# Optimization experiments

Measured on AMD Instinct MI355X. Metric: run time of the kernel, lower is better.

## Reference

```python
"""Hybrid bidirectional encoder layer (parallel gated branches), applied to two request batches with shared weights.

Inputs:  x_prompt (BATCH, SEQ, D_MODEL), x_sample (DEC_BATCH, DEC_SEQ, D_MODEL), per-layer weights stacked on a leading DEPTH axis,
         one T5 relative-position bias table (T5_BUCKETS, H_B) shared by all layers.
Outputs: (y_prompt (BATCH, SEQ, D_MODEL), y_sample (DEC_BATCH, DEC_SEQ, D_MODEL)).

Per layer: h = RMSNorm(x); one combined input projection h @ w_in is partitioned into
  branch A: 2-D neighbourhood attention (q,k,v) + SiLU gate path z_a
  branch B: windowed grouped-query attention with sink logit + T5 bias (q,k,v) + SiLU gate path z_b
  merge gates g_a, g_b (per channel, D_MODEL wide)
Each branch output is multiplied by silu(z), projected to D_MODEL, the two are merged as
sigmoid(g_a)*A + sigmoid(g_b)*B, and one output projection w_out writes back to the residual stream.
"""
import math
import jax, jax.numpy as jnp
from jax import lax
import numpy as np

D_MODEL = 1024
BATCH = 8
SEQ = 4096
DEPTH = 1
DEC_BATCH = 8
DEC_SEQ = 8192

HEAD_DIM = 64
H_A = 8
H_B = 8
KVH_B = 2
G_B = H_B // KVH_B
W_A = H_A * HEAD_DIM
W_B = H_B * HEAD_DIM
W_KV_B = KVH_B * HEAD_DIM
GRID_W = 64
NA_ROWS = 8
NA_COLS = 16
WINDOW = 128
BLOCK = 128
T5_BUCKETS = 32
T5_MAX_DIST = 128
EPS = 1e-6
SPLITS = (W_A, W_A, W_A, W_A, W_B, W_KV_B, W_KV_B, W_B, D_MODEL, D_MODEL)
D_IN = sum(SPLITS)


def rmsnorm(x, g):
    xf = x.astype(jnp.float32)
    y = xf * lax.rsqrt(jnp.mean(xf * xf, axis=-1, keepdims=True) + EPS)
    return (y * g.astype(jnp.float32)).astype(x.dtype)


def t5_bucket(rel):
    """Bidirectional T5 bucket of relative position rel = key_pos - query_pos."""
    half = T5_BUCKETS // 2
    max_exact = half // 2
    n = jnp.abs(rel)
    large = max_exact + (jnp.log(jnp.maximum(n, 1).astype(jnp.float32) / max_exact)
                         / math.log(T5_MAX_DIST / max_exact) * (half - max_exact)).astype(jnp.int32)
    large = jnp.minimum(large, half - 1)
    return jnp.where(rel > 0, half, 0) + jnp.where(n < max_exact, n, large)


def neighbourhood_attention(q, k, v, rpb):
    """2-D neighbourhood attention on the (ROWS, GRID_W) token grid.
    q, k, v: (B, L, H_A, HEAD_DIM) (already QK-normed); rpb: (H_A, 2*NA_ROWS-1, 2*NA_COLS-1).
    Each query attends to the kr x NA_COLS clamped window of grid neighbours. Returns (B, L, W_A)."""
    B, L, H, dh = q.shape
    rows = L // GRID_W
    kr = min(NA_ROWS, rows)
    qg = q.reshape(B, rows, GRID_W, H, dh)
    kg = k.reshape(B, rows, GRID_W, H, dh)
    vg = v.reshape(B, rows, GRID_W, H, dh)
    col = np.arange(GRID_W)
    cs = np.clip(col - NA_COLS // 2, 0, GRID_W - NA_COLS)
    cidx = cs[:, None] + np.arange(NA_COLS)[None, :]
    dc_idx = (cidx - col[:, None]) + (NA_COLS - 1)
    scale = 1.0 / math.sqrt(dh)

    def row_step(args):
        r, q_r = args
        rs = jnp.clip(r - kr // 2, 0, rows - kr)
        k_rows = lax.dynamic_slice_in_dim(kg, rs, kr, axis=1)
        v_rows = lax.dynamic_slice_in_dim(vg, rs, kr, axis=1)
        k_n = k_rows[:, :, cidx]
        v_n = v_rows[:, :, cidx]
        dr_idx = rs + jnp.arange(kr) - r + (NA_ROWS - 1)
        bias = rpb[:, dr_idx[None, :, None], dc_idx[:, None, :]]
        s = jnp.einsum('bqhd,brqchd->bhqrc', q_r, k_n).astype(jnp.float32) * scale
        s = s + bias[None].astype(jnp.float32)
        p = jax.nn.softmax(s.reshape(B, H, GRID_W, kr * NA_COLS), axis=-1)
        p = p.reshape(B, H, GRID_W, kr, NA_COLS).astype(v.dtype)
        return jnp.einsum('bhqrc,brqchd->bqhd', p, v_n)

    q_rows = jnp.moveaxis(qg, 1, 0)
    out = lax.map(row_step, (jnp.arange(rows), q_rows))
    return jnp.moveaxis(out, 0, 1).reshape(B, L, H * dh)


def window_gqa_attention(q, k, v, t5_table, sink):
    """Bidirectional windowed GQA (|i-j| <= WINDOW) in banded blocks, T5 bias, per-head sink logit.
    q: (B, L, H_B, dh), k, v: (B, L, KVH_B, dh); t5_table: (T5_BUCKETS, H_B); sink: (H_B,). Returns (B, L, W_B)."""
    B, L, H, dh = q.shape
    nb = L // BLOCK
    pad = ((0, 0), (BLOCK, BLOCK), (0, 0), (0, 0))
    kp = jnp.pad(k, pad).reshape(B, nb + 2, BLOCK, KVH_B, dh)
    vp = jnp.pad(v, pad).reshape(B, nb + 2, BLOCK, KVH_B, dh)
    kb = jnp.concatenate([kp[:, :-2], kp[:, 1:-1], kp[:, 2:]], axis=2)
    vb = jnp.concatenate([vp[:, :-2], vp[:, 1:-1], vp[:, 2:]], axis=2)
    qb = q.reshape(B, nb, BLOCK, KVH_B, G_B, dh)
    scale = 1.0 / math.sqrt(dh)
    s = jnp.einsum('bnqkgd,bnskd->bnkgqs', qb, kb).astype(jnp.float32) * scale
    sidx = jnp.arange(3 * BLOCK)
    rel = sidx[None, :] - BLOCK - jnp.arange(BLOCK)[:, None]
    key_pos = jnp.arange(nb)[:, None] * BLOCK + sidx[None, :] - BLOCK
    mask = (jnp.abs(rel) <= WINDOW)[None] & ((key_pos >= 0) & (key_pos < L))[:, None, :]
    bias = jnp.transpose(t5_table[t5_bucket(rel)], (2, 0, 1)).reshape(KVH_B, G_B, BLOCK, 3 * BLOCK)
    s = s + bias[None, None].astype(jnp.float32)
    s = jnp.where(mask[None, :, None, None], s, jnp.float32(-1e30))
    sink_l = jnp.broadcast_to(sink.astype(jnp.float32).reshape(1, 1, KVH_B, G_B, 1, 1),
                              s.shape[:-1] + (1,))
    p = jax.nn.softmax(jnp.concatenate([s, sink_l], axis=-1), axis=-1)[..., :-1].astype(v.dtype)
    o = jnp.einsum('bnkgqs,bnskd->bnqkgd', p, vb)
    return o.reshape(B, L, H * dh)


def encoder_layer(x, norm_g, w_in, qn_a, kn_a, rpb_a, qn_b, kn_b, sink_b, w_o_a, w_o_b, w_out, t5_table):
    B, L, D = x.shape
    h = rmsnorm(x, norm_g)
    proj = h @ w_in
    qa, ka, va, za, qb, kb, vb, zb, ga, gb = jnp.split(proj, np.cumsum(SPLITS)[:-1], axis=-1)
    qa = rmsnorm(qa.reshape(B, L, H_A, HEAD_DIM), qn_a)
    ka = rmsnorm(ka.reshape(B, L, H_A, HEAD_DIM), kn_a)
    va = va.reshape(B, L, H_A, HEAD_DIM)
    oa = neighbourhood_attention(qa, ka, va, rpb_a) * jax.nn.silu(za)
    oa = oa @ w_o_a
    qb = rmsnorm(qb.reshape(B, L, H_B, HEAD_DIM), qn_b)
    kb = rmsnorm(kb.reshape(B, L, KVH_B, HEAD_DIM), kn_b)
    vb = vb.reshape(B, L, KVH_B, HEAD_DIM)
    ob = window_gqa_attention(qb, kb, vb, t5_table, sink_b) * jax.nn.silu(zb)
    ob = ob @ w_o_b
    merged = jax.nn.sigmoid(ga) * oa + jax.nn.sigmoid(gb) * ob
    return x + merged @ w_out


def setup_inputs(seed: int = 0) -> dict:
    key = jax.random.key(seed)
    ks = jax.random.split(key, 16)
    f32 = jnp.float32
    nrm = lambda k, shape, s: jax.random.normal(k, shape, f32) * s
    return {
        "x_prompt": nrm(ks[0], (BATCH, SEQ, D_MODEL), 1.0),
        "x_sample": nrm(ks[1], (DEC_BATCH, DEC_SEQ, D_MODEL), 1.0),
        "norm_g": 1.0 + nrm(ks[2], (DEPTH, D_MODEL), 0.02),
        "w_in": nrm(ks[3], (DEPTH, D_MODEL, D_IN), D_MODEL ** -0.5),
        "qn_a": 1.0 + nrm(ks[4], (DEPTH, HEAD_DIM), 0.02),
        "kn_a": 1.0 + nrm(ks[5], (DEPTH, HEAD_DIM), 0.02),
        "rpb_a": nrm(ks[6], (DEPTH, H_A, 2 * NA_ROWS - 1, 2 * NA_COLS - 1), 0.1),
        "qn_b": 1.0 + nrm(ks[7], (DEPTH, HEAD_DIM), 0.02),
        "kn_b": 1.0 + nrm(ks[8], (DEPTH, HEAD_DIM), 0.02),
        "sink_b": nrm(ks[9], (DEPTH, H_B), 0.5),
        "w_o_a": nrm(ks[10], (DEPTH, W_A, D_MODEL), W_A ** -0.5),
        "w_o_b": nrm(ks[11], (DEPTH, W_B, D_MODEL), W_B ** -0.5),
        "w_out": nrm(ks[12], (DEPTH, D_MODEL, D_MODEL), D_MODEL ** -0.5),
        "t5_table": nrm(ks[13], (T5_BUCKETS, H_B), 0.1),
    }


def reference(x_prompt, x_sample, norm_g, w_in, qn_a, kn_a, rpb_a, qn_b, kn_b, sink_b,
              w_o_a, w_o_b, w_out, t5_table):
    y_prompt = x_prompt
    y_sample = x_sample
    for l in range(DEPTH):
        params = (norm_g[l], w_in[l], qn_a[l], kn_a[l], rpb_a[l], qn_b[l], kn_b[l], sink_b[l],
                  w_o_a[l], w_o_b[l], w_out[l], t5_table)
        y_prompt = encoder_layer(y_prompt, *params)
        y_sample = encoder_layer(y_sample, *params)
    return (y_prompt, y_sample)
```

## Files before the change

### kernel.hip

```cpp
#include <hip/hip_runtime.h>
#include <cstdio>
#include <cstdint>
namespace pg8 {
#define PG8_LAS __attribute__((address_space(3)))
typedef unsigned short bf16_t;
typedef short bf16x8 __attribute__((ext_vector_type(8)));
typedef float f32x4 __attribute__((ext_vector_type(4)));
typedef unsigned u32x4 __attribute__((ext_vector_type(4)));
typedef int i32x4 __attribute__((ext_vector_type(4)));
constexpr int BM = 256, BK = 64, HALF = 128, HTB = HALF * BK * 2  , STAGE_BYTES = 8 * HTB, NXCD = 8, WGM = 8;

__host__ __device__ __forceinline__ int lds_byte(int r, int c) { const int st = (r >> 4) * 2 + (c >> 5), rr = r & 15, cc = c & 31, ob = rr * 64 + cc * 2; return st * 1024 + (ob ^ (((ob >> 9) & 1) << 5)); }
__host__ __device__ __forceinline__ void stage_rc(int b, int& R, int& C) { const int st = b / 1024, sb = b % 1024, swz = sb ^ (((sb >> 9) & 1) << 5); R = (st >> 1) * 16 + swz / 64; C = (st & 1) * 32 + (swz % 64) / 2; }
__host__ __device__ __forceinline__ int perm32(int rho) { const int n = rho >> 4, i = rho & 15; return 8 * (i >> 2) + 4 * n + (i & 3); }

struct Unit { int pm, pn, kh; };
struct Gemm { const bf16_t* A; const bf16_t* Bt; int lda, ldb, K; };

struct StaticOrder {
    int nM, nN, nwg, G, c, ks;
    __host__ __device__ void init(int M, int N, int G_, int c_, int ks_ = 1) { nM = M / BM; nN = N / BM; nwg = nM * nN; G = G_; c = c_; ks = ks_; }
    __host__ __device__ bool next(int i, Unit& u) const {
        const int it = (ks == 2) ? (i >> 1) : i; u.kh = (ks == 2) ? (i & 1) : 0;
        const long L = (long)it * G + c; if (L >= nwg) return false;
        int wgid = (int)L; { const int q = nwg / NXCD, r = nwg % NXCD, xcd = wgid % NXCD, off = wgid / NXCD; wgid = (xcd < r ? xcd * (q + 1) : r * (q + 1) + (xcd - r) * q) + off; }
        const int nig = WGM * nN, gid = wgid / nig, fm = gid * WGM, gsz = (nM - fm) < WGM ? (nM - fm) : WGM;
        u.pm = fm + ((wgid % nig) % gsz); u.pn = (wgid % nig) / gsz; return true;
    }
    __device__ __forceinline__ void a_ready(const Unit&) const {}
    __device__ __forceinline__ void done(const Unit&) const {}
};

__device__ __forceinline__ unsigned cvt_pk_bf16(float lo, float hi) { unsigned r; asm volatile("v_cvt_pk_bf16_f32 %0, %1, %2" : "=v"(r) : "v"(lo), "v"(hi)); return r; }
__device__ __forceinline__ float bf_lo(unsigned w) { return __uint_as_float(w << 16); }
__device__ __forceinline__ float bf_hi(unsigned w) { return __uint_as_float(w & 0xffff0000u); }
__device__ __forceinline__ float sigmoidf_(float v) { return __builtin_amdgcn_rcpf(1.0f + __builtin_amdgcn_exp2f(-1.4426950408889634f * v)); }

constexpr float C2 = 0.125f * 1.4426950408889634f;
constexpr float LOG2E = 1.4426950408889634f;

__device__ __forceinline__ void swap8(u32x4& a, u32x4& b, bool up) {
    const u32x4 send = up ? a : b; u32x4 recv;
#pragma unroll
    for (int k = 0; k < 4; ++k) recv[k] = (unsigned)__builtin_amdgcn_mov_dpp((int)send[k], 0x128, 0xf, 0xf, false);
    const u32x4 first = up ? recv : a, second = up ? b : recv; a = first; b = second;
}
__device__ __forceinline__ void swap8f(f32x4& a, f32x4& b, bool up) { u32x4 x = __builtin_bit_cast(u32x4, a), y = __builtin_bit_cast(u32x4, b); swap8(x, y, up); a = __builtin_bit_cast(f32x4, x); b = __builtin_bit_cast(f32x4, y); }

__device__ __forceinline__ void proj_rows(f32x4 (&v)[2][2], bool norm, float sc, const f32x4 (&wv)[2][2], bf16_t* rowp, size_t ld, bool up) {
    if (norm) {
        float ss = 0.f;
#pragma unroll
        for (int bj = 0; bj < 2; ++bj)
#pragma unroll
            for (int n = 0; n < 2; ++n) { const f32x4 x = v[bj][n]; ss += (x[0] * x[0] + x[1] * x[1]) + (x[2] * x[2] + x[3] * x[3]); }
        ss += __shfl_xor(ss, 16); ss += __shfl_xor(ss, 32);
// ... 8 lines not shown
    o1.x = cvt_pk_bf16(v[1][0][0], v[1][0][1]); o1.y = cvt_pk_bf16(v[1][0][2], v[1][0][3]); o1.z = cvt_pk_bf16(v[1][1][0], v[1][1][1]); o1.w = cvt_pk_bf16(v[1][1][2], v[1][1][3]);
    swap8(o0, o1, up);
    __builtin_nontemporal_store(o0, (u32x4*)rowp); __builtin_nontemporal_store(o1, (u32x4*)(rowp + (size_t)8 * ld));
}
struct EpiProjI8 {
    static constexpr bool PERM = true, AFTER_DRAIN = false;
    bf16_t *QA, *KA, *VA, *ZA, *QB, *KVB, *ZB; unsigned char* G8; const PG8_LAS float* wL; const float* rowscale; const PG8_LAS float* csL; PG8_LAS float* rsL;
    struct Pre {};
    __device__ __forceinline__ void preload(Pre&, const Unit& u, int wr, int wc, int fr, int fq) const {
        if (wr == 0 && wc == 0) __builtin_amdgcn_global_load_lds((const unsigned*)(rowscale + u.pm * BM + (fq * 16 + fr) * 4), (PG8_LAS unsigned*)rsL, 16, 0, 0);
    }
    __device__ __forceinline__ static float sum_fq(float x) {
        { auto rr = __builtin_amdgcn_permlane16_swap(__float_as_uint(x), __float_as_uint(x), false, false); x = __uint_as_float(rr[0]) + __uint_as_float(rr[1]); }
        { auto rr = __builtin_amdgcn_permlane32_swap(__float_as_uint(x), __float_as_uint(x), false, false); x = __uint_as_float(rr[0]) + __uint_as_float(rr[1]); }
        return x;
    }
    __device__ __forceinline__ void operator()(const f32x4 (&acc)[2][2][4][2], const Unit& u, int wr, int wc, int fr, int fq, const Pre&) const {
        const int pn = u.pn;
        const bool up = (fr & 8) != 0;
        float rs[8];
#pragma unroll
        for (int g = 0; g < 8; ++g) rs[g] = rsL[(g >> 2) * HALF + wr * 64 + (g & 3) * 16 + fr];
        f32x4 csv[2][2];
#pragma unroll
        for (int bj = 0; bj < 2; ++bj)
#pragma unroll
            for (int n = 0; n < 2; ++n) csv[bj][n] = *(const PG8_LAS f32x4*)(csL + pn * BM + wc * 64 + 32 * bj + 8 * fq + 4 * n);
        if (pn >= 13) {
            unsigned char* gp = G8 + (size_t)(u.pm * 8 + (pn - 13)) * 65536 + (size_t)(((wr * 4 + wc) * 64) + fq * 16 + fr) * 16;
#pragma unroll
            for (int bj = 0; bj < 2; ++bj)
#pragma unroll
                for (int n = 0; n < 2; ++n) csv[bj][n] = csv[bj][n] * -LOG2E;
#pragma unroll
            for (int g = 0; g < 8; ++g) {
                const float rsc = rs[g];
                u32x4 o;
#pragma unroll
                for (int bj = 0; bj < 2; ++bj)
#pragma unroll
                    for (int n = 0; n < 2; ++n) {
                        f32x4 x = __builtin_convertvector(__builtin_bit_cast(i32x4, acc[g >> 2][bj][g & 3][n]), f32x4) * (csv[bj][n] * rsc);
#pragma unroll
                        for (int i = 0; i < 4; ++i) x[i] = __builtin_amdgcn_exp2f(x[i]);
                        x = x + 1.0f;
#pragma unroll
                        for (int i = 0; i < 4; ++i) x[i] = __builtin_amdgcn_rcpf(x[i]);
                        x = x * 255.0f + 0.5f;
                        o[bj * 2 + n] = (unsigned)x[0] | ((unsigned)x[1] << 8) | ((unsigned)x[2] << 16) | ((unsigned)x[3] << 24); }
                __builtin_nontemporal_store(o, (u32x4*)(gp + g * 8192));
            }
            return;
        }
        bf16_t* base; int ld = 512, coff; int w = 64; bool norm = false; float sc = 1.0f;
        if (pn < 2)        { base = QA;  coff = pn * 256;        norm = true; w = 0; sc = C2; }
        else if (pn < 4)   { base = KA;  coff = (pn - 2) * 256;  norm = true; w = 64; }
        else if (pn < 6)   { base = VA;  coff = (pn - 4) * 256; }
        else if (pn < 8)   { base = ZA;  coff = (pn - 6) * 256; }
        else if (pn < 10)  { base = QB;  coff = (pn - 8) * 256;  norm = true; w = 128; sc = C2; }
        else if (pn == 10) { base = KVB; ld = 256; coff = 0;     norm = wc < 2; w = 192; }
        else               { base = ZB;  coff = (pn - 11) * 256; }
        const int col0 = coff + wc * 64 + 8 * fq + (up ? 32 : 0);
        const size_t ldz = (size_t)ld;
        bf16_t* const p0 = base + (size_t)(u.pm * BM + wr * 64 + (fr & 7)) * ldz + col0;
        f32x4 wv[2][2];
#pragma unroll
        for (int bj = 0; bj < 2; ++bj)
#pragma unroll
            for (int n = 0; n < 2; ++n) wv[bj][n] = *(const PG8_LAS f32x4*)(wL + w + 32 * bj + 8 * fq + 4 * n) * sc;
#pragma unroll
        for (int g = 0; g < 8; ++g) {
            const float r = rs[g];
            f32x4 v[2][2];
            if (norm) {
#pragma unroll
                for (int bj = 0; bj < 2; ++bj)
#pragma unroll
                    for (int n = 0; n < 2; ++n) v[bj][n] = __builtin_convertvector(__builtin_bit_cast(i32x4, acc[g >> 2][bj][g & 3][n]), f32x4) * csv[bj][n];
                f32x4 s4 = v[0][0] * v[0][0];
                s4 = __builtin_elementwise_fma(v[0][1], v[0][1], s4); s4 = __builtin_elementwise_fma(v[1][0], v[1][0], s4); s4 = __builtin_elementwise_fma(v[1][1], v[1][1], s4);
                const float ss = sum_fq((s4[0] + s4[1]) + (s4[2] + s4[3]));
                const float f = r * __builtin_amdgcn_rsqf((r * r) * ss * (1.0f / 64.0f) + 1e-6f);
#pragma unroll
                for (int bj = 0; bj < 2; ++bj)
#pragma unroll
                    for (int n = 0; n < 2; ++n) v[bj][n] = v[bj][n] * (wv[bj][n] * f);
            } else {
#pragma unroll
                for (int bj = 0; bj < 2; ++bj)
#pragma unroll
                    for (int n = 0; n < 2; ++n) v[bj][n] = __builtin_convertvector(__builtin_bit_cast(i32x4, acc[g >> 2][bj][g & 3][n]), f32x4) * (csv[bj][n] * r);
            }
            u32x4 o0, o1;
            o0.x = cvt_pk_bf16(v[0][0][0], v[0][0][1]); o0.y = cvt_pk_bf16(v[0][0][2], v[0][0][3]); o0.z = cvt_pk_bf16(v[0][1][0], v[0][1][1]); o0.w = cvt_pk_bf16(v[0][1][2], v[0][1][3]);
            o1.x = cvt_pk_bf16(v[1][0][0], v[1][0][1]); o1.y = cvt_pk_bf16(v[1][0][2], v[1][0][3]); o1.z = cvt_pk_bf16(v[1][1][0], v[1][1][1]); o1.w = cvt_pk_bf16(v[1][1][2], v[1][1][3]);
            swap8(o0, o1, up);
            bf16_t* rowp = p0 + (size_t)((g >> 2) * HALF + (g & 3) * 16) * ldz;
            __builtin_nontemporal_store(o0, (u32x4*)rowp); __builtin_nontemporal_store(o1, (u32x4*)(rowp + 8 * ldz));
        }
    }
};

struct EpiMerge {
    static constexpr bool PERM = true, AFTER_DRAIN = false;
    bf16_t* U; const unsigned char* G8;
    struct Pre {}; __device__ __forceinline__ void preload(Pre&, const Unit&, int, int, int, int) const {}
    __device__ __forceinline__ static f32x4 ub4(unsigned w) { return (f32x4){(float)(w & 255u), (float)((w >> 8) & 255u), (float)((w >> 16) & 255u), (float)(w >> 24)}; }
    __device__ __forceinline__ void mid(f32x4 (&acc)[2][2][4][2], const Unit& u, int wr, int wc, int fr, int fq) const {
        const unsigned char* ga = G8 + (size_t)(u.pm * 8 + u.pn) * 65536 + (size_t)(((wr * 4 + wc) * 64) + fq * 16 + fr) * 16;
        const unsigned char* gb = ga + 4 * 65536;
        u32x4 qa = *(const u32x4*)ga, qb = *(const u32x4*)gb;
#pragma unroll
        for (int c = 0; c < 8; ++c) {
            const u32x4 ca = qa, cb = qb;
            if (c + 1 < 8) { qa = *(const u32x4*)(ga + (c + 1) * 8192); qb = *(const u32x4*)(gb + (c + 1) * 8192); }
#pragma unroll
            for (int bj = 0; bj < 2; ++bj)
// ... 136 lines not shown
            PG8_WAIT_L(8); PG8_BAR; PG8_WAIT_L(0); PG8_MMA(0, 0, At, B0); PG8_BAR; PG8_SCHED;
            PG8_LDB(B1, 0, 1); PG8_STAGE(PG8_SB(0, 0), b2, voffB);
            PG8_BAR; PG8_WAIT_L(0); PG8_MMA(0, 1, At, B1); PG8_BAR;
            PG8_LDA(At, 0, 1); PG8_STAGE(PG8_SA(0, 0), a2, voffA);
            PG8_BAR; PG8_WAIT_L(0); PG8_MMA(1, 0, At, B0); PG8_BAR; PG8_SCHED;
            PG8_STAGE(PG8_SB(0, 1), b2 + hstepB, voffB);
            PG8_WAIT_V(6); PG8_BAR; PG8_MMA(1, 1, At, B1); PG8_BAR;
            PG8_LDB(B0, 1, 0); PG8_SCHED; PG8_LDA(At, 1, 0); PG8_STAGE(PG8_SA(0, 1), a2 + hstepA, voffA);
            PG8_WAIT_L(8); PG8_BAR; PG8_WAIT_L(0); PG8_MMA(0, 0, At, B0); PG8_BAR; PG8_SCHED;
            PG8_LDB(B1, 1, 1); PG8_STAGE(PG8_SB(1, 0), b3, voffB);
            PG8_BAR; PG8_WAIT_L(0); PG8_MMA(0, 1, At, B1); PG8_BAR;
            PG8_LDA(At, 1, 1); PG8_STAGE(PG8_SA(1, 0), a3, voffA);
            PG8_BAR; PG8_WAIT_L(0); PG8_MMA(1, 0, At, B0); PG8_BAR; PG8_SCHED;
            PG8_STAGE(PG8_SB(1, 1), b3 + hstepB, voffB);
            PG8_WAIT_V(6); PG8_BAR; PG8_MMA(1, 1, At, B1); PG8_BAR;
            }
        }
        if constexpr (ALIGN_EPI) { if (wr == 0) PG8_BAR; }
        if constexpr (!Epi::AFTER_DRAIN) { E(acc, cur, wr, wc, fr, fq, pre); S.done(cur); }
        if (!has_next) break;
        if (nxt.kh == 0) {
#pragma unroll
        for (int a = 0; a < 2; ++a)
#pragma unroll
            for (int b = 0; b < 2; ++b)
#pragma unroll
                for (int m = 0; m < 4; ++m)
#pragma unroll
                    for (int n = 0; n < 2; ++n) acc[a][b][m][n] = (f32x4){0.f, 0.f, 0.f, 0.f};
        }
        cur = nxt; cA = nA; cB = nB; ++ui;
        if constexpr (ALIGN_EPI) { if (wr == 1) PG8_BAR; }
    }
    PG8_WAIT_V(0);
    if constexpr (!ALIGN_EPI) { if (wr == 0) PG8_BAR; }
    PG8_BAR;
    if constexpr (Epi::AFTER_DRAIN) { E.fused(acc, cur, wr, wc, fr, fq, lds, wid, lane); S.done(cur); }
#undef PG8_SA
#undef PG8_SB
#undef PG8_STAGE
#undef PG8_LDA
#undef PG8_LDB
#undef PG8_MMA
#undef PG8_WAIT_V
#undef PG8_WAIT_L
#undef PG8_BAR
#undef PG8_SCHED
}
}

constexpr int NWAVES = 8;
constexpr int DM = 1024, DIN = 5376, SEQ_P = 4096, SEQ_S = 8192, NB = 8;
constexpr int MP = NB * SEQ_P, MS = NB * SEQ_S, M = MP + MS;
constexpr size_t MiB = 1u << 20;
constexpr size_t WS_CTL = 0, CTL_ZERO_BYTES = 1 * MiB;
constexpr size_t WS_WIN = 2 * MiB, WS_WO = 13 * MiB, WS_WOUT = 15 * MiB;
constexpr size_t WS_XN = 32 * MiB;
constexpr size_t WS_QA = 224 * MiB, WS_KA = 320 * MiB, WS_VA = 416 * MiB, WS_ZA = 512 * MiB, WS_QB = 608 * MiB, WS_ZB = 704 * MiB, WS_KVB = 800 * MiB;
constexpr size_t WS_MRG = WS_QA;
constexpr size_t WS_XN8 = 848 * MiB, WS_RSC = 944 * MiB, WS_WG8 = 946 * MiB;
constexpr size_t WS_END = 952 * MiB;
constexpr int NBF = 0, NI8 = 5376;
constexpr int CW_CMAX = 8192;
constexpr int CW_BAR = 4096;
constexpr int RING_OFF = 0, RING_BYTES = 131072, LDS_BYTES = 163840, LDSCTL_OFF = LDS_BYTES - 1024, MISC_OFF = LDSCTL_OFF + 320, ATT_LDS_BYTES = LDSCTL_OFF;

#define GAS __attribute__((address_space(1)))
#define LAS __attribute__((address_space(3)))
typedef unsigned short bf16;
typedef unsigned v4u __attribute__((ext_vector_type(4)));
typedef float f32x4 __attribute__((ext_vector_type(4)));
typedef GAS unsigned gu32;
#define LDS_WAIT() asm volatile("s_waitcnt lgkmcnt(0)" ::: "memory")
#define VM_WAIT() asm volatile("s_waitcnt vmcnt(0)" ::: "memory")
__device__ __forceinline__ unsigned f2bf(float f) { unsigned u = __builtin_bit_cast(unsigned, f); return (u + 0x7fffu + ((u >> 16) & 1u)) >> 16; }
__device__ __forceinline__ unsigned pk2(float lo, float hi) { return f2bf(lo) | (f2bf(hi) << 16); }
__device__ __forceinline__ float bf2f(unsigned short b) { return __uint_as_float((unsigned)b << 16); }

#define XB_TMO      128
#define XB_XCNT(j)  (256  + 64 * (j))
#define XB_XSUB(j)  (1280 + 64 * (j))
#define XB_XGEN(j)  (2304 + 64 * (j))
#define XB_TOP      3328
#define XB_TOPGEN   3392
#define XCD_BAR_WORDS 3456
#define XB_SPIN_CAP (1u << 18)

__device__ __forceinline__ unsigned xb_ld(unsigned* p)              { return __hip_atomic_load(p, __ATOMIC_RELAXED, __HIP_MEMORY_SCOPE_AGENT); }
__device__ __forceinline__ unsigned xb_add(unsigned* p, unsigned v) { return __hip_atomic_fetch_add(p, v, __ATOMIC_RELAXED, __HIP_MEMORY_SCOPE_AGENT); }
__device__ __forceinline__ unsigned xb_xcc_id() { return (unsigned)__builtin_amdgcn_s_getreg((3 << 11) | 20) & 0xFu; }
#define XB_SPIN(cond, bar) do { unsigned _sp = 0; while (cond) { __builtin_amdgcn_s_sleep(1); \
    if ((++_sp & 255u) == 0u) { if (xb_ld(&(bar)[XB_TMO])) break; if (_sp > XB_SPIN_CAP) { atomicAdd(&(bar)[XB_TMO], 1u); break; } } } } while (0)

struct XcdBarrier {
    unsigned* bar; unsigned x;
    volatile LAS unsigned* st;
};

__device__ __forceinline__ XcdBarrier xcd_barrier_post(unsigned* bar, volatile LAS unsigned* st) {
    XcdBarrier b; b.bar = bar; b.x = xb_xcc_id(); b.st = st;
    if (threadIdx.x == 0) (void)xb_add(&bar[XB_XCNT(b.x)], 1u);
    return b;
}
__device__ __forceinline__ void xcd_barrier_complete(unsigned* bar, unsigned x, unsigned& nloc, unsigned& nx) {
    const unsigned G = gridDim.x * gridDim.y * gridDim.z;
    unsigned sum, cnt, mine, sp = 0u;
// ... 328 lines not shown
    for (int k = 0; k < 6; ++k) { float v = 0.f;
#pragma unroll
        for (int w = 0; w < NWAVES; ++w) v = fmaxf(v, red[w * 6 + k]); mx[k] = v; }
    const float M0a = pg8::C2 * 64.f * mx[0] * mx[1] + pg8::LOG2E * mx[4], M0b = pg8::C2 * 64.f * mx[2] * mx[3] + pg8::LOG2E * mx[5];
    LAS float* t5L = (LAS float*)(L + L_T5);
    for (int i = tid; i < 8 * 384; i += NWAVES * 64) { const int h = i / 384, rel = (i % 384) - 192; const int n = rel < 0 ? -rel : rel;
        t5L[i] = (n <= 128) ? F.t5[t5_bucket(rel) * 8 + h] * pg8::LOG2E - M0b : -INFINITY; }
    __syncthreads();
    if (tid == 0) { red[48] = M0b; red[49] = M0a; }
    __syncthreads();
}

__device__ __forceinline__ void glds16(const void* gsrc, unsigned lds_dst) { unsigned keep;
    asm volatile("s_mov_b32 %0, m0\n\ts_mov_b32 m0, %2\n\ts_nop 0\n\tglobal_load_lds_dwordx4 %1, off\n\ts_mov_b32 m0, %0" : "=&s"(keep) : "v"(gsrc), "s"(lds_dst) : "memory"); }
#define ATT_WAIT_BAR(N) asm volatile("s_waitcnt vmcnt(" #N ") lgkmcnt(0)\n\ts_barrier" ::: "memory")
#define ATT_WB_CASE(N) case N: ATT_WAIT_BAR(N); break;
__device__ __forceinline__ void wait_bar(int n) {
    switch (n < 0 ? 0 : (n > 20 ? 20 : n)) { ATT_WB_CASE(0) ATT_WB_CASE(1) ATT_WB_CASE(2) ATT_WB_CASE(3) ATT_WB_CASE(4) ATT_WB_CASE(5) ATT_WB_CASE(6) ATT_WB_CASE(7) ATT_WB_CASE(8) ATT_WB_CASE(9) ATT_WB_CASE(10)
        ATT_WB_CASE(11) ATT_WB_CASE(12) ATT_WB_CASE(13) ATT_WB_CASE(14) ATT_WB_CASE(15) ATT_WB_CASE(16) ATT_WB_CASE(17) ATT_WB_CASE(18) ATT_WB_CASE(19) default: ATT_WAIT_BAR(20); break; } }
#define ATT_WV_CASE(N) case N: asm volatile("s_waitcnt vmcnt(" #N ")" ::: "memory"); break;
__device__ __forceinline__ void wait_vm(int n) {
    switch (n < 0 ? 0 : (n > 20 ? 20 : n)) { ATT_WV_CASE(0) ATT_WV_CASE(1) ATT_WV_CASE(2) ATT_WV_CASE(3) ATT_WV_CASE(4) ATT_WV_CASE(5) ATT_WV_CASE(6) ATT_WV_CASE(7) ATT_WV_CASE(8) ATT_WV_CASE(9) ATT_WV_CASE(10)
        ATT_WV_CASE(11) ATT_WV_CASE(12) ATT_WV_CASE(13) ATT_WV_CASE(14) ATT_WV_CASE(15) ATT_WV_CASE(16) ATT_WV_CASE(17) ATT_WV_CASE(18) ATT_WV_CASE(19) default: asm volatile("s_waitcnt vmcnt(20)" ::: "memory"); break; } }
struct VmBook {
    int since_pair, since_z, since_q;
    __device__ __forceinline__ void init() { since_pair = since_z = since_q = 1 << 20; }
    __device__ __forceinline__ void issued(int n) { since_pair += n; since_z += n; since_q += n; }
};
__device__ __forceinline__ void dma_rows32(const bf16* p_lane, size_t pitch8, unsigned dst) {
#pragma unroll
    for (int i = 0; i < 4; ++i) glds16(p_lane + i * pitch8, (unsigned)__builtin_amdgcn_readfirstlane(dst + i * 1024));
}

__device__ __forceinline__ void decodeA(int ui, int& h, int& rows, int& base, int& r0) {
    int seq, rg;
    if (ui < 1024) { seq = ui >> 7; h = (ui >> 4) & 7; rg = ui & 15; rows = SEQ_P / 64; base = seq * SEQ_P; }
    else { const int u2 = ui - 1024; seq = u2 >> 8; h = (u2 >> 5) & 7; rg = u2 & 31; rows = SEQ_S / 64; base = MP + seq * SEQ_S; }
    r0 = 4 * rg;
}
__device__ __forceinline__ void build_rpb(Frame& F, LAS char* L, int h) {
    LAS float* rpbL = (LAS float*)(L + L_RPB); const float M0a = ((const LAS float*)(L + L_RED))[49];
    for (int i = F.tid; i < 16 * 64; i += NWAVES * 64) { const int row = i >> 6, col = i & 63;
        float v = 0.f; if (row == 15) v = -INFINITY; else if (col >= 16 && col <= 46) v = F.rpb[(h * 15 + row) * 31 + (col - 16)] * pg8::LOG2E - M0a;
        rpbL[i] = v; }
}
__device__ __forceinline__ int rotA(int a, int T) { const int r0 = ((a + 11) / 12) * 12; return (r0 < a + T) ? r0 - a : 0; }
__device__ __forceinline__ int rowA(int a, int T, int k0, int p) { return (p < T - k0) ? a + k0 + p : a + p - (T - k0); }
struct CursorA {
    int u, t, T, k0; const bf16* pk; const bf16* pv;
    __device__ __forceinline__ void load_unit(const Frame& F, int klo, int vlo) {
        int h, rows, base, r0; decodeA(u, h, rows, base, r0);
        const int rs_lo = clampi(r0 - 4, 0, rows - 8), rs_hi = clampi(r0 - 1, 0, rows - 8) + 8; T = rs_hi - rs_lo; t = 0; k0 = rotA(rs_lo, T);
        const size_t tok = (size_t)(base + rs_lo * 64);
        pk = F.KA + tok * 512 + h * 64 + klo; pv = F.VA + tok * 512 + h * 64 + vlo;
    }
};
#define ATT_DMA(cur, slot) do { const unsigned so_ = (unsigned)(slot) * BUF_BYTES; glds16((cur).pk, (unsigned)__builtin_amdgcn_readfirstlane(kdst + so_)); glds16((cur).pv, (unsigned)__builtin_amdgcn_readfirstlane(vdst + so_)); } while (0)
#define ATT_QFRAGS() do { _Pragma("unroll") for (int d0 = 0; d0 < 4; ++d0) qr[d0] = *(const LAS bf16x8*)(L + L_Q + w * 4096 + r32 * 128 + (2 * d0 + hi) * 16); } while (0)

template <bool DO_COMPUTE = true, bool DO_EPI = true>
__device__ __forceinline__ void phase_A(Frame& F, LAS char* L) {
    const int lane = F.lane, w = F.wave, r32 = lane & 31, hi = lane >> 5;
    const int rp = w >> 2, cb = w & 3, c0 = 16 * cb, cw = (cb == 0) ? 0 : (cb == 1) ? 8 : (cb == 2) ? 24 : 32;
    const int c = c0 + (r32 & 15);
    const int lo = clampi(c - 8, 0, 48) - cw;
    f32x16 colmask;
#pragma unroll
    for (int r = 0; r < 16; ++r) colmask[r] = ((unsigned)(crow(r, 0) + 4 * hi - lo) < 16u) ? 0.f : -INFINITY;
    int koff[4];
    { const int row = cw + r32;
#pragma unroll
      for (int d0 = 0; d0 < 4; ++d0) koff[d0] = row * 128 + (((2 * d0 + hi) ^ ((row >> 1) & 7)) << 4); }
    const int voff = KB_BYTES + (cw + 4 * hi + ((lane & 15) >> 2)) * 64 + ((lane >> 4) & 1) * 32 + (lane & 3) * 8;
    const int krow = 8 * w + (lane >> 3), klo = krow * 512 + (((lane & 7) ^ ((krow >> 1) & 7)) << 3);
    const int vlo = (16 * (w & 3) + (lane >> 2)) * 512 + (w >> 2) * 32 + (lane & 3) * 8;
    const unsigned lds0 = (unsigned)(uintptr_t)L;
    const unsigned kdst = lds0 + L_KV + w * 1024, vdst = lds0 + L_KV + KB_BYTES + (w >> 2) * DHS + (w & 3) * 1024;
    const unsigned qdst = lds0 + L_Q + w * 4096, zdst = lds0 + L_ZO + w * 4096;
    const int qz_lane = (lane >> 3) * 512 + (lane & 7) * 8;
    const LAS float* rpbL = (const LAS float*)(L + L_RPB);
    const int NU = 3072;
    CursorA cur; cur.u = F.vcu; cur.load_unit(F, klo, vlo);
    int cur_h; { int rows_, base_, r0_; decodeA(F.vcu, cur_h, rows_, base_, r0_); }
    build_rpb(F, L, cur_h);
#define ATT_A_PIECE(P, uu, dst, i) do { int h_, rows_, base_, r0_; decodeA((uu), h_, rows_, base_, r0_); \
        glds16((P) + (size_t)(base_ + (r0_ + 2 * rp) * 64 + c0 + ((i) >> 1) * 64 + ((i) & 1) * 8) * 512 + h_ * 64 + qz_lane, (unsigned)__builtin_amdgcn_readfirstlane((dst) + (i) * 1024)); } while (0)
    VmBook vb; vb.init();
#pragma unroll
    for (int i = 0; i < 4; ++i) ATT_A_PIECE(F.QA, F.vcu, qdst, i);
    vb.issued(4); vb.since_q = 0;
    bool more = true; int wslot = 0, rslot = 0;
#define ATT_ISSUE_TILE() do { { const size_t ro_ = (size_t)(rowA(0, cur.T, cur.k0, cur.t)) * (64 * 512); const unsigned so_ = (unsigned)wslot * BUF_BYTES; \
            glds16(cur.pk + ro_, (unsigned)__builtin_amdgcn_readfirstlane(kdst + so_)); glds16(cur.pv + ro_, (unsigned)__builtin_amdgcn_readfirstlane(vdst + so_)); } \
        wslot = (wslot + 1) & (NS - 1); vb.issued(2); vb.since_pair = 0; \
        if (cur.t + 1 < cur.T) { ++cur.t; } else if (cur.u + F.G < NU) { cur.u += F.G; cur.load_unit(F, klo, vlo); } else { more = false; } } while (0)
    { const int np0 = (cur.T - cur.t >= 2) ? 2 : 1; ATT_ISSUE_TILE(); if (np0 == 2) ATT_ISSUE_TILE(); }
    for (int ui = F.vcu; ui < NU; ui += F.G) {
        int h, rows, base, r0; decodeA(ui, h, rows, base, r0);
        const int rs_lo = clampi(r0 - 4, 0, rows - 8), rs_hi = clampi(r0 - 1, 0, rows - 8) + 8, T = rs_hi - rs_lo;
        const int rA = r0 + 2 * rp, r = rA + (r32 >> 4);
        const int rs_r = clampi(r - 4, 0, rows - 8), k0 = rotA(rs_lo, T);
        const int rs_w0 = clampi(rA - 4, 0, rows - 8), rs_w1 = clampi(rA - 3, 0, rows - 8) + 8;
        if (h != cur_h) { ATT_WAIT_BAR(0); build_rpb(F, L, h); cur_h = h; ATT_WAIT_BAR(0); }
        f32x16 o[2]; o[0] = f32x16{}; o[1] = f32x16{}; float lsum = 0.f;
        bf16x8 qr[4];
        const int un = (ui + F.G < NU) ? ui + F.G : ui;
        int ss = 0;
        for (int t = 0; t < T; ++ss) {
            const int n = (T - t >= 2) ? 2 : 1;
            { int w_ = vb.since_pair; if (ss == 0 && vb.since_q < w_) w_ = vb.since_q; wait_bar(w_); }
            if (ss == 0) ATT_QFRAGS();
            const int np = more ? ((cur.T - cur.t >= 2) ? 2 : 1) : 0;
            if (np >= 1) ATT_ISSUE_TILE();
#pragma unroll
            for (int i = 0; i < 2; ++i) if (i < n) {
                const LAS char* buf = L + L_KV + ((rslot + i) & (NS - 1)) * BUF_BYTES;
                const int kr = rowA(rs_lo, T, k0, t + i);
                const bool valid = kr >= rs_r && kr < rs_r + 8; const int trow = valid ? kr - r + 7 : 15;
                const LAS float* tab = rpbL + (trow * 64 + 16 + cw - c + 15 + 4 * hi);
                if (DO_COMPUTE && kr >= rs_w0 && kr < rs_w1) subtile<true>(buf, koff, buf + voff, tab, colmask, qr, o, lsum);
                if (i == 0 && np >= 2) ATT_ISSUE_TILE();
            }
            if (ss == 0) {
#pragma unroll
                for (int i = 0; i < 4; ++i) ATT_A_PIECE(F.ZA, ui, zdst, i);
                vb.issued(4); vb.since_z = 0; }
            if (ss == 1) {
#pragma unroll
                for (int i = 0; i < 4; ++i) ATT_A_PIECE(F.QA, un, qdst, i);
                vb.issued(4); vb.since_q = 0; }
            rslot = (rslot + n) & (NS - 1); t += n;
        }
        { auto rr = __builtin_amdgcn_permlane32_swap(__float_as_uint(lsum), __float_as_uint(lsum), false, false); lsum = __uint_as_float(rr[0]) + __uint_as_float(rr[1]); }
        const int tok0 = base + rA * 64 + c0;
        wait_vm(vb.since_z);
        if (DO_EPI) { wave_epilogue(L, w, lane, o, lsum, F.XN, tok0, tok0 + 64, h * 64); vb.issued(4); }
    }
    ATT_WAIT_BAR(0);
#undef ATT_ISSUE_TILE
#undef ATT_A_PIECE
}

__device__ __forceinline__ void decodeB(int ui, int& kvh, int& Ls, int& base, int& p0) {
    int seq, pb;
    if (ui < 1024) { seq = ui >> 7; kvh = (ui >> 6) & 1; pb = ui & 63; Ls = SEQ_P; base = seq * SEQ_P; }
    else { const int u2 = ui - 1024; seq = u2 >> 8; kvh = (u2 >> 7) & 1; pb = u2 & 127; Ls = SEQ_S; base = MP + seq * SEQ_S; }
    p0 = 64 * pb;
}
struct CursorB {
    int u, t, T; const bf16* pk; const bf16* pv;
    __device__ __forceinline__ void load_unit(const Frame& F, int klo, int vlo) {
        int kvh, Ls, base, p0; decodeB(u, kvh, Ls, base, p0);
        int t_lo = 0, t_hi = 5; if (p0 < 128) t_lo = (128 - p0) >> 6; if (p0 + 192 > Ls) t_hi = 5 - ((p0 + 192 - Ls) >> 6);
        t = t_lo; T = t_hi;
        const long tok = (long)base + p0 - 128 + 64 * t_lo;
        pk = F.KVB + tok * 256 + kvh * 64 + klo; pv = F.KVB + tok * 256 + 128 + kvh * 64 + vlo;
    }
    __device__ __forceinline__ void advance(const Frame& F, int klo, int vlo, int NU) {
        if (t + 1 < T) { ++t; pk += 64 * 256; pv += 64 * 256; }
        else if (u + F.G < NU) { u += F.G; load_unit(F, klo, vlo); }
    }
};

__device__ __forceinline__ void phase_B(Frame& F, LAS char* L) {
    const int lane = F.lane, w = F.wave, r32 = lane & 31, hi = lane >> 5;
    const int gq = w >> 1, half = w & 1;
    int koff[4];
#pragma unroll
    for (int d0 = 0; d0 < 4; ++d0) koff[d0] = r32 * 128 + (((2 * d0 + hi) ^ ((r32 >> 1) & 7)) << 4);
    const int voff = KB_BYTES + (4 * hi + ((lane & 15) >> 2)) * 64 + ((lane >> 4) & 1) * 32 + (lane & 3) * 8;
    const int krow = 8 * w + (lane >> 3), klo = krow * 256 + (((lane & 7) ^ ((krow >> 1) & 7)) << 3);
    const int vlo = (16 * (w & 3) + (lane >> 2)) * 256 + (w >> 2) * 32 + (lane & 3) * 8;
    const unsigned lds0 = (unsigned)(uintptr_t)L;
    const unsigned kdst = lds0 + L_KV + w * 1024, vdst = lds0 + L_KV + KB_BYTES + (w >> 2) * DHS + (w & 3) * 1024;
    const unsigned qdst = lds0 + L_Q + w * 4096, zdst = lds0 + L_ZO + w * 4096;
    const int qz_lane = (lane >> 3) * 512 + (lane & 7) * 8;
    const LAS float* t5L = (const LAS float*)(L + L_T5);
    const float M0b = ((const LAS float*)(L + L_RED))[48];
    const float sink_e0 = __builtin_amdgcn_exp2f(F.sink[gq] * pg8::LOG2E - M0b), sink_e1 = __builtin_amdgcn_exp2f(F.sink[4 + gq] * pg8::LOG2E - M0b);
    const f32x16 dummy = f32x16{};
    const int NU = 3072;
    CursorB cur; cur.u = F.vcu; cur.load_unit(F, klo, vlo);
#define ATT_B_PIECE(P, uu, dst, i) do { int kvh_, Ls_, base_, p0_; decodeB((uu), kvh_, Ls_, base_, p0_); \
        glds16((P) + (size_t)(base_ + p0_ + 32 * half + 8 * (i)) * 512 + (kvh_ * 4 + gq) * 64 + qz_lane, (unsigned)__builtin_amdgcn_readfirstlane((dst) + (i) * 1024)); } while (0)
    VmBook vb; vb.init();
#pragma unroll
    for (int i = 0; i < 4; ++i) ATT_B_PIECE(F.QB, F.vcu, qdst, i);
    vb.issued(4); vb.since_q = 0;
    bool more = true; int wslot = 0, rslot = 0;
#define ATT_ISSUE_TILE() do { ATT_DMA(cur, wslot); wslot = (wslot + 1) & (NS - 1); vb.issued(2); vb.since_pair = 0; \
        if (cur.t + 1 < cur.T) { ++cur.t; cur.pk += 64 * 256; cur.pv += 64 * 256; } else if (cur.u + F.G < NU) { cur.u += F.G; cur.load_unit(F, klo, vlo); } else { more = false; } } while (0)
    { const int np0 = (cur.T - cur.t >= 2) ? 2 : 1; ATT_ISSUE_TILE(); if (np0 == 2) ATT_ISSUE_TILE(); }
    for (int ui = F.vcu; ui < NU; ui += F.G) {
        int kvh, Ls, base, p0; decodeB(ui, kvh, Ls, base, p0);
        const int h = kvh * 4 + gq, pq = p0 + 32 * half, qpos = pq + r32;
        int t_lo = 0, t_hi = 5; if (p0 < 128) t_lo = (128 - p0) >> 6; if (p0 + 192 > Ls) t_hi = 5 - ((p0 + 192 - Ls) >> 6);
        f32x16 o[2]; o[0] = f32x16{}; o[1] = f32x16{}; float lsum = 0.f;
        bf16x8 qr[4];
        const int un = (ui + F.G < NU) ? ui + F.G : ui;
        int ss = 0;
        for (int t = t_lo; t < t_hi; ++ss) {
            const int n = (t_hi - t >= 2) ? 2 : 1;
            { int w_ = vb.since_pair; if (ss == 0 && vb.since_q < w_) w_ = vb.since_q; wait_bar(w_); }
            if (ss == 0) ATT_QFRAGS();
            const int np = more ? ((cur.T - cur.t >= 2) ? 2 : 1) : 0;
            if (np >= 1) ATT_ISSUE_TILE();
#pragma unroll
            for (int i = 0; i < 2; ++i) if (i < n) {
                const LAS char* buf = L + L_KV + ((rslot + i) & (NS - 1)) * BUF_BYTES;
                const LAS float* tab0 = t5L + (h * 384 + (p0 - 128 + 64 * (t + i)) - qpos + 192 + 4 * hi);
                const int ks = p0 - 128 + 64 * (t + i);
                if (ks + 31 >= pq - 128) subtile<false>(buf, koff, buf + voff, tab0, dummy, qr, o, lsum);
                if (i == 0 && np >= 2) ATT_ISSUE_TILE();
                if (ks + 32 <= pq + 31 + 128) subtile<false>(buf + 4096, koff, buf + voff + 2048, tab0 + 32, dummy, qr, o, lsum);
                if (i == 0) {
                    if (ss == 0) {
#pragma unroll
                        for (int k = 0; k < 4; ++k) ATT_B_PIECE(F.ZB, ui, zdst, k);
                        vb.issued(4); vb.since_z = 0; }
                    if (ss == 1) {
#pragma unroll
                        for (int k = 0; k < 4; ++k) ATT_B_PIECE(F.QB, un, qdst, k);
                        vb.issued(4); vb.since_q = 0; }
                }
            }
            rslot = (rslot + n) & (NS - 1); t += n;
        }
        { auto rr = __builtin_amdgcn_permlane32_swap(__float_as_uint(lsum), __float_as_uint(lsum), false, false); lsum = __uint_as_float(rr[0]) + __uint_as_float(rr[1]); }
        lsum += kvh ? sink_e1 : sink_e0;
        const int tok0 = base + pq;
        wait_vm(vb.since_z);
        wave_epilogue(L, w, lane, o, lsum, F.XN, tok0, tok0 + 16, 512 + h * 64); vb.issued(4);
    }
    ATT_WAIT_BAR(0);
#undef ATT_ISSUE_TILE
#undef ATT_B_PIECE
}
#undef ATT_DMA
#undef ATT_QFRAGS
}

#ifndef MK_N_LAUNCHES
#define MK_N_LAUNCHES 1
#endif
constexpr int N_PHASES = 5;
constexpr int N_LAUNCHES = MK_N_LAUNCHES;
struct Args { const float* in[14]; float* out; unsigned char* ws; int ph_lo, ph_hi; };
__global__ void __launch_bounds__(NWAVES * 64, 2) enc_fwd(Args args) {
    extern __shared__ __attribute__((aligned(16))) unsigned char lds[];
    Frame F;
    F.lds = (LAS unsigned char*)lds;
    F.MISC = (volatile LAS unsigned*)(F.lds + MISC_OFF);
    F.tid = threadIdx.x; F.lane = F.tid & 63; F.wave = __builtin_amdgcn_readfirstlane(F.tid >> 6);
    F.G = gridDim.x; { const int bx = blockIdx.x; F.vcu = (F.G % 8 == 0) ? (bx % 8) * (F.G / 8) + bx / 8 : bx; }
    unsigned char* ws = args.ws;
    F.ctl = (gu32*)(ws + WS_CTL);
    F.xp = args.in[0]; F.xs = args.in[1]; F.norm_g = args.in[2]; F.w_in = args.in[3]; F.qn_a = args.in[4]; F.kn_a = args.in[5]; F.rpb = args.in[6];
    F.qn_b = args.in[7]; F.kn_b = args.in[8]; F.sink = args.in[9]; F.w_o_a = args.in[10]; F.w_o_b = args.in[11]; F.w_out = args.in[12]; F.t5 = args.in[13];
    F.out = args.out;
    F.Win_t = (bf16*)(ws + WS_WIN); F.Wo_t = (bf16*)(ws + WS_WO); F.Wout_t = (bf16*)(ws + WS_WOUT);
    F.XN = (bf16*)(ws + WS_XN); F.QA = (bf16*)(ws + WS_QA); F.KA = (bf16*)(ws + WS_KA); F.VA = (bf16*)(ws + WS_VA); F.ZA = (bf16*)(ws + WS_ZA);
    F.QB = (bf16*)(ws + WS_QB); F.ZB = (bf16*)(ws + WS_ZB); F.KVB = (bf16*)(ws + WS_KVB); F.MRG = (bf16*)(ws + WS_MRG); F.XN8 = ws + WS_XN8; F.WG8 = ws + WS_WG8; F.RSC = (float*)(ws + WS_RSC); F.CS = (float*)(ws + WS_RSC + 512 * 1024);
    bf16* Gt = (bf16*)args.out;
    for (int u = F.tid; u < (LDS_BYTES - LDSCTL_OFF) / 4; u += NWAVES * 64) ((LAS unsigned*)(F.lds + LDSCTL_OFF))[u] = 0u;
    __syncthreads();
    XcdBarrier bar; bar.bar = (unsigned*)(F.ctl + CW_BAR); bar.x = 0; bar.st = nullptr;
    if (N_LAUNCHES == 1) bar = xcd_barrier_post((unsigned*)(F.ctl + CW_BAR), F.MISC + 8);
// ... 69 lines not shown
```

Measured before the change: 1.400 ms.

## Store per-head Q/K/V/Z in head-planar layout and drop sub-tile window skips

The projection epilogue now writes each 64-wide head slice into its own plane of M rows by 64 columns, instead of interleaving heads in 512- or 256-wide token rows. Both attention kernels' K/V/Q/Z load addressing is updated to the new plane pitch, so each head's tile is read from contiguous 128-byte rows and fetches span fewer scattered lines. Separately, branch B no longer skips out-of-window 32-key subtiles and always computes both halves. That relies on the bias table masking those keys, and it adds MFMA work at the window edges in exchange for simpler control flow.

```diff
diff --git a/kernel.hip b/kernel.hip
--- a/kernel.hip
+++ b/kernel.hip
@@ -2,6 +2,7 @@
 #include <cstdio>
 #include <cstdint>
 namespace pg8 {
+constexpr int MROWS = 98304;
 #define PG8_LAS __attribute__((address_space(3)))
 typedef unsigned short bf16_t;
 typedef short bf16x8 __attribute__((ext_vector_type(8)));
@@ -116,17 +117,17 @@
             }
             return;
         }
-        bf16_t* base; int ld = 512, coff; int w = 64; bool norm = false; float sc = 1.0f;
-        if (pn < 2)        { base = QA;  coff = pn * 256;        norm = true; w = 0; sc = C2; }
-        else if (pn < 4)   { base = KA;  coff = (pn - 2) * 256;  norm = true; w = 64; }
-        else if (pn < 6)   { base = VA;  coff = (pn - 4) * 256; }
-        else if (pn < 8)   { base = ZA;  coff = (pn - 6) * 256; }
-        else if (pn < 10)  { base = QB;  coff = (pn - 8) * 256;  norm = true; w = 128; sc = C2; }
-        else if (pn == 10) { base = KVB; ld = 256; coff = 0;     norm = wc < 2; w = 192; }
-        else               { base = ZB;  coff = (pn - 11) * 256; }
-        const int col0 = coff + wc * 64 + 8 * fq + (up ? 32 : 0);
-        const size_t ldz = (size_t)ld;
-        bf16_t* const p0 = base + (size_t)(u.pm * BM + wr * 64 + (fr & 7)) * ldz + col0;
+        bf16_t* base; int plane; int w = 64; bool norm = false; float sc = 1.0f;
+        if (pn < 2)        { base = QA;  plane = pn * 4 + wc;        norm = true; w = 0; sc = C2; }
+        else if (pn < 4)   { base = KA;  plane = (pn - 2) * 4 + wc;  norm = true; w = 64; }
+        else if (pn < 6)   { base = VA;  plane = (pn - 4) * 4 + wc; }
+        else if (pn < 8)   { base = ZA;  plane = (pn - 6) * 4 + wc; }
+        else if (pn < 10)  { base = QB;  plane = (pn - 8) * 4 + wc;  norm = true; w = 128; sc = C2; }
+        else if (pn == 10) { base = KVB; plane = wc;                 norm = wc < 2; w = 192; }
+        else               { base = ZB;  plane = (pn - 11) * 4 + wc; }
+        const int col0 = 8 * fq + (up ? 32 : 0);
+        const size_t ldz = 64;
+        bf16_t* const p0 = base + ((size_t)plane * MROWS + (size_t)(u.pm * BM + wr * 64 + (fr & 7))) * ldz + col0;
         f32x4 wv[2][2];
 #pragma unroll
         for (int bj = 0; bj < 2; ++bj)
@@ -369,6 +370,7 @@
 constexpr int NWAVES = 8;
 constexpr int DM = 1024, DIN = 5376, SEQ_P = 4096, SEQ_S = 8192, NB = 8;
 constexpr int MP = NB * SEQ_P, MS = NB * SEQ_S, M = MP + MS;
+static_assert(M == pg8::MROWS, "plane pitch");
 constexpr size_t MiB = 1u << 20;
 constexpr size_t WS_CTL = 0, CTL_ZERO_BYTES = 1 * MiB;
 constexpr size_t WS_WIN = 2 * MiB, WS_WO = 13 * MiB, WS_WOUT = 15 * MiB;
@@ -803,7 +805,7 @@
         int h, rows, base, r0; decodeA(u, h, rows, base, r0);
         const int rs_lo = clampi(r0 - 4, 0, rows - 8), rs_hi = clampi(r0 - 1, 0, rows - 8) + 8; T = rs_hi - rs_lo; t = 0; k0 = rotA(rs_lo, T);
         const size_t tok = (size_t)(base + rs_lo * 64);
-        pk = F.KA + tok * 512 + h * 64 + klo; pv = F.VA + tok * 512 + h * 64 + vlo;
+        pk = F.KA + ((size_t)h * M + tok) * 64 + klo; pv = F.VA + ((size_t)h * M + tok) * 64 + vlo;
     }
 };
 #define ATT_DMA(cur, slot) do { const unsigned so_ = (unsigned)(slot) * BUF_BYTES; glds16((cur).pk, (unsigned)__builtin_amdgcn_readfirstlane(kdst + so_)); glds16((cur).pv, (unsigned)__builtin_amdgcn_readfirstlane(vdst + so_)); } while (0)
@@ -823,25 +825,25 @@
 #pragma unroll
       for (int d0 = 0; d0 < 4; ++d0) koff[d0] = row * 128 + (((2 * d0 + hi) ^ ((row >> 1) & 7)) << 4); }
     const int voff = KB_BYTES + (cw + 4 * hi + ((lane & 15) >> 2)) * 64 + ((lane >> 4) & 1) * 32 + (lane & 3) * 8;
-    const int krow = 8 * w + (lane >> 3), klo = krow * 512 + (((lane & 7) ^ ((krow >> 1) & 7)) << 3);
-    const int vlo = (16 * (w & 3) + (lane >> 2)) * 512 + (w >> 2) * 32 + (lane & 3) * 8;
+    const int krow = 8 * w + (lane >> 3), klo = krow * 64 + (((lane & 7) ^ ((krow >> 1) & 7)) << 3);
+    const int vlo = (16 * (w & 3) + (lane >> 2)) * 64 + (w >> 2) * 32 + (lane & 3) * 8;
     const unsigned lds0 = (unsigned)(uintptr_t)L;
     const unsigned kdst = lds0 + L_KV + w * 1024, vdst = lds0 + L_KV + KB_BYTES + (w >> 2) * DHS + (w & 3) * 1024;
     const unsigned qdst = lds0 + L_Q + w * 4096, zdst = lds0 + L_ZO + w * 4096;
-    const int qz_lane = (lane >> 3) * 512 + (lane & 7) * 8;
+    const int qz_lane = (lane >> 3) * 64 + (lane & 7) * 8;
     const LAS float* rpbL = (const LAS float*)(L + L_RPB);
     const int NU = 3072;
     CursorA cur; cur.u = F.vcu; cur.load_unit(F, klo, vlo);
     int cur_h; { int rows_, base_, r0_; decodeA(F.vcu, cur_h, rows_, base_, r0_); }
     build_rpb(F, L, cur_h);
 #define ATT_A_PIECE(P, uu, dst, i) do { int h_, rows_, base_, r0_; decodeA((uu), h_, rows_, base_, r0_); \
-        glds16((P) + (size_t)(base_ + (r0_ + 2 * rp) * 64 + c0 + ((i) >> 1) * 64 + ((i) & 1) * 8) * 512 + h_ * 64 + qz_lane, (unsigned)__builtin_amdgcn_readfirstlane((dst) + (i) * 1024)); } while (0)
+        glds16((P) + ((size_t)h_ * M + (size_t)(base_ + (r0_ + 2 * rp) * 64 + c0 + ((i) >> 1) * 64 + ((i) & 1) * 8)) * 64 + qz_lane, (unsigned)__builtin_amdgcn_readfirstlane((dst) + (i) * 1024)); } while (0)
     VmBook vb; vb.init();
 #pragma unroll
     for (int i = 0; i < 4; ++i) ATT_A_PIECE(F.QA, F.vcu, qdst, i);
     vb.issued(4); vb.since_q = 0;
     bool more = true; int wslot = 0, rslot = 0;
-#define ATT_ISSUE_TILE() do { { const size_t ro_ = (size_t)(rowA(0, cur.T, cur.k0, cur.t)) * (64 * 512); const unsigned so_ = (unsigned)wslot * BUF_BYTES; \
+#define ATT_ISSUE_TILE() do { { const size_t ro_ = (size_t)(rowA(0, cur.T, cur.k0, cur.t)) * (64 * 64); const unsigned so_ = (unsigned)wslot * BUF_BYTES; \
             glds16(cur.pk + ro_, (unsigned)__builtin_amdgcn_readfirstlane(kdst + so_)); glds16(cur.pv + ro_, (unsigned)__builtin_amdgcn_readfirstlane(vdst + so_)); } \
         wslot = (wslot + 1) & (NS - 1); vb.issued(2); vb.since_pair = 0; \
         if (cur.t + 1 < cur.T) { ++cur.t; } else if (cur.u + F.G < NU) { cur.u += F.G; cur.load_unit(F, klo, vlo); } else { more = false; } } while (0)
@@ -905,10 +907,10 @@
         int t_lo = 0, t_hi = 5; if (p0 < 128) t_lo = (128 - p0) >> 6; if (p0 + 192 > Ls) t_hi = 5 - ((p0 + 192 - Ls) >> 6);
         t = t_lo; T = t_hi;
         const long tok = (long)base + p0 - 128 + 64 * t_lo;
-        pk = F.KVB + tok * 256 + kvh * 64 + klo; pv = F.KVB + tok * 256 + 128 + kvh * 64 + vlo;
+        pk = F.KVB + ((long)kvh * M + tok) * 64 + klo; pv = F.KVB + ((long)(2 + kvh) * M + tok) * 64 + vlo;
     }
     __device__ __forceinline__ void advance(const Frame& F, int klo, int vlo, int NU) {
-        if (t + 1 < T) { ++t; pk += 64 * 256; pv += 64 * 256; }
+        if (t + 1 < T) { ++t; pk += 64 * 64; pv += 64 * 64; }
         else if (u + F.G < NU) { u += F.G; load_unit(F, klo, vlo); }
     }
 };
@@ -920,12 +922,12 @@
 #pragma unroll
     for (int d0 = 0; d0 < 4; ++d0) koff[d0] = r32 * 128 + (((2 * d0 + hi) ^ ((r32 >> 1) & 7)) << 4);
     const int voff = KB_BYTES + (4 * hi + ((lane & 15) >> 2)) * 64 + ((lane >> 4) & 1) * 32 + (lane & 3) * 8;
-    const int krow = 8 * w + (lane >> 3), klo = krow * 256 + (((lane & 7) ^ ((krow >> 1) & 7)) << 3);
-    const int vlo = (16 * (w & 3) + (lane >> 2)) * 256 + (w >> 2) * 32 + (lane & 3) * 8;
+    const int krow = 8 * w + (lane >> 3), klo = krow * 64 + (((lane & 7) ^ ((krow >> 1) & 7)) << 3);
+    const int vlo = (16 * (w & 3) + (lane >> 2)) * 64 + (w >> 2) * 32 + (lane & 3) * 8;
     const unsigned lds0 = (unsigned)(uintptr_t)L;
     const unsigned kdst = lds0 + L_KV + w * 1024, vdst = lds0 + L_KV + KB_BYTES + (w >> 2) * DHS + (w & 3) * 1024;
     const unsigned qdst = lds0 + L_Q + w * 4096, zdst = lds0 + L_ZO + w * 4096;
-    const int qz_lane = (lane >> 3) * 512 + (lane & 7) * 8;
+    const int qz_lane = (lane >> 3) * 64 + (lane & 7) * 8;
     const LAS float* t5L = (const LAS float*)(L + L_T5);
     const float M0b = ((const LAS float*)(L + L_RED))[48];
     const float sink_e0 = __builtin_amdgcn_exp2f(F.sink[gq] * pg8::LOG2E - M0b), sink_e1 = __builtin_amdgcn_exp2f(F.sink[4 + gq] * pg8::LOG2E - M0b);
@@ -933,14 +935,14 @@
     const int NU = 3072;
     CursorB cur; cur.u = F.vcu; cur.load_unit(F, klo, vlo);
 #define ATT_B_PIECE(P, uu, dst, i) do { int kvh_, Ls_, base_, p0_; decodeB((uu), kvh_, Ls_, base_, p0_); \
-        glds16((P) + (size_t)(base_ + p0_ + 32 * half + 8 * (i)) * 512 + (kvh_ * 4 + gq) * 64 + qz_lane, (unsigned)__builtin_amdgcn_readfirstlane((dst) + (i) * 1024)); } while (0)
+        glds16((P) + ((size_t)(kvh_ * 4 + gq) * M + (size_t)(base_ + p0_ + 32 * half + 8 * (i))) * 64 + qz_lane, (unsigned)__builtin_amdgcn_readfirstlane((dst) + (i) * 1024)); } while (0)
     VmBook vb; vb.init();
 #pragma unroll
     for (int i = 0; i < 4; ++i) ATT_B_PIECE(F.QB, F.vcu, qdst, i);
     vb.issued(4); vb.since_q = 0;
     bool more = true; int wslot = 0, rslot = 0;
 #define ATT_ISSUE_TILE() do { ATT_DMA(cur, wslot); wslot = (wslot + 1) & (NS - 1); vb.issued(2); vb.since_pair = 0; \
-        if (cur.t + 1 < cur.T) { ++cur.t; cur.pk += 64 * 256; cur.pv += 64 * 256; } else if (cur.u + F.G < NU) { cur.u += F.G; cur.load_unit(F, klo, vlo); } else { more = false; } } while (0)
+        if (cur.t + 1 < cur.T) { ++cur.t; cur.pk += 64 * 64; cur.pv += 64 * 64; } else if (cur.u + F.G < NU) { cur.u += F.G; cur.load_unit(F, klo, vlo); } else { more = false; } } while (0)
     { const int np0 = (cur.T - cur.t >= 2) ? 2 : 1; ATT_ISSUE_TILE(); if (np0 == 2) ATT_ISSUE_TILE(); }
     for (int ui = F.vcu; ui < NU; ui += F.G) {
         int kvh, Ls, base, p0; decodeB(ui, kvh, Ls, base, p0);
@@ -960,10 +962,9 @@
             for (int i = 0; i < 2; ++i) if (i < n) {
                 const LAS char* buf = L + L_KV + ((rslot + i) & (NS - 1)) * BUF_BYTES;
                 const LAS float* tab0 = t5L + (h * 384 + (p0 - 128 + 64 * (t + i)) - qpos + 192 + 4 * hi);
-                const int ks = p0 - 128 + 64 * (t + i);
-                if (ks + 31 >= pq - 128) subtile<false>(buf, koff, buf + voff, tab0, dummy, qr, o, lsum);
+                subtile<false>(buf, koff, buf + voff, tab0, dummy, qr, o, lsum);
                 if (i == 0 && np >= 2) ATT_ISSUE_TILE();
-                if (ks + 32 <= pq + 31 + 128) subtile<false>(buf + 4096, koff, buf + voff + 2048, tab0 + 32, dummy, qr, o, lsum);
+                subtile<false>(buf + 4096, koff, buf + voff + 2048, tab0 + 32, dummy, qr, o, lsum);
                 if (i == 0) {
                     if (ss == 0) {
 #pragma unroll
```

Measured after the change: 1.387 ms. No clear change (-0.9%).
